# Performance work log

Hardware: AMD Instinct MI355X
Metric: run time of the kernel (lower is better)

The kernel has to match this reference:

```python
import math
import jax, jax.numpy as jnp
from jax import lax
import numpy as np

D_MODEL = 1024
BATCH = 4
SEQ = 4096
DEPTH = 2
DEC_BATCH = 8
DEC_SEQ = 64
PAST_LEN = 1024

CHUNK = 64
Q_BLOCK = 128
N_EVEN = (DEPTH + 1) // 2
N_ODD = DEPTH // 2
HEAD_DIM = 64
H_A = 4
DK_A = HEAD_DIM
DV_A = 2 * HEAD_DIM
H_B = 8
DK_B = HEAD_DIM
H_C = D_MODEL // HEAD_DIM
C_PAST_CHUNKS = 8
C_BAND_PAST = C_PAST_CHUNKS * CHUNK
REL_CLIP = 256
D_FF = 4 * D_MODEL
NORM_EPS = 1e-6
A_QK = H_A * 2 * DK_A
A_V = H_A * DV_A
B_QK = H_B * DK_B
D_IN_EVEN = 2 * A_QK + A_V + 3 * B_QK + H_B
D_MIX = A_V + B_QK
NEG_INF = -1e30


def rmsnorm(x, g):
    xf = x.astype(jnp.float32)
    y = xf * lax.rsqrt(jnp.mean(xf * xf, axis=-1, keepdims=True) + NORM_EPS)
    return (y * g.astype(jnp.float32)).astype(x.dtype)


def alibi_slopes():
    return 2.0 ** (-8.0 * jnp.arange(1, H_A + 1, dtype=jnp.float32) / H_A)


def diff_attention(q, k, v, q_pos, k_pos, lam):
    s = jnp.einsum('bqhmd,bkhmd->bmhqk', q, k).astype(jnp.float32) * (DK_A ** -0.5)
    dist = jnp.abs(q_pos[:, None] - k_pos[None, :]).astype(jnp.float32)
    bias = -alibi_slopes()[:, None, None] * dist
    visible = (k_pos[None, :] // CHUNK) <= (q_pos[:, None] // CHUNK)
    p = jax.nn.softmax(jnp.where(visible, s + bias, NEG_INF), axis=-1)
    w = p[:, 0] - lam * p[:, 1]
    return jnp.einsum('bhqk,bkhd->bqhd', w.astype(v.dtype), v)


def forgetting_attention(q, k, v, cum_q, cum_k, q_pos, k_pos):
    s = jnp.einsum('bqhd,bkhd->bhqk', q, k).astype(jnp.float32) * (DK_B ** -0.5)
    decay = jnp.swapaxes(cum_q, 1, 2)[..., :, None] - jnp.swapaxes(cum_k, 1, 2)[..., None, :]
    visible = k_pos[None, :] <= q_pos[:, None]
    p = jax.nn.softmax(jnp.where(visible, s + decay, NEG_INF), axis=-1)
    return jnp.einsum('bhqk,bkhd->bqhd', p.astype(v.dtype), v)


def chunk_band_attention(q, k, v, q_pos, k_pos, table):
    s = jnp.einsum('bqhd,bkhd->bhqk', q, k).astype(jnp.float32) * (HEAD_DIM ** -0.5)
    rel = jnp.clip(q_pos[:, None] - k_pos[None, :], -REL_CLIP, REL_CLIP) + REL_CLIP
    bias = table.astype(jnp.float32)[:, rel]
    qc = q_pos[:, None] // CHUNK
    kc = k_pos[None, :] // CHUNK
    visible = (k_pos[None, :] >= 0) & (kc <= qc) & (kc >= qc - C_PAST_CHUNKS)
    p = jax.nn.softmax(jnp.where(visible, s + bias, NEG_INF), axis=-1)
    return jnp.einsum('bhqk,bkhd->bqhd', p.astype(v.dtype), v)


def diff_lambda(lq1, lk1, lq2, lk2, lam_init):
    f = jnp.float32
    return (jnp.exp(jnp.sum(lq1.astype(f) * lk1.astype(f)))
            - jnp.exp(jnp.sum(lq2.astype(f) * lk2.astype(f))) + lam_init)


def even_project(h, w_in, b_f):
    B, T, _ = h.shape
    z = h @ w_in
    cuts = np.cumsum([A_QK, A_QK, A_V, B_QK, B_QK, B_QK]).tolist()
    qa, ka, va, qb, kb, vb, fz = jnp.split(z, cuts, axis=-1)
    qa = qa.reshape(B, T, H_A, 2, DK_A)
    ka = ka.reshape(B, T, H_A, 2 * DK_A)
    va = va.reshape(B, T, H_A, DV_A)
    qb = qb.reshape(B, T, H_B, DK_B)
    kb = kb.reshape(B, T, H_B, DK_B)
    vb = vb.reshape(B, T, H_B, DK_B)
    logf = jax.nn.log_sigmoid(fz.astype(jnp.float32) + b_f.astype(jnp.float32))
    return qa, ka, va, qb, kb, vb, logf


def even_merge(oa, ob, subln_g, lam_init, w_out):
    B, T = oa.shape[:2]
    oa = rmsnorm(oa, subln_g) * (1.0 - lam_init)
    o = jnp.concatenate([oa.reshape(B, T, A_V), ob.reshape(B, T, B_QK)], axis=-1)
    return o @ w_out


def even_mixer_prompt(h, w_in, b_f, lam, subln_g, lam_init, w_out):
    B, T, _ = h.shape
    qa, ka, va, qb, kb, vb, logf = even_project(h, w_in, b_f)
    cum = jnp.cumsum(logf, axis=1)
    pos = jnp.arange(T, dtype=jnp.int32)
    ka5 = ka.reshape(B, T, H_A, 2, DK_A)

    def block(i):
        start = i * Q_BLOCK
        q_pos = start + jnp.arange(Q_BLOCK, dtype=jnp.int32)
        oa = diff_attention(lax.dynamic_slice_in_dim(qa, start, Q_BLOCK, axis=1), ka5, va, q_pos, pos, lam)
        ob = forgetting_attention(lax.dynamic_slice_in_dim(qb, start, Q_BLOCK, axis=1), kb, vb,
                                  lax.dynamic_slice_in_dim(cum, start, Q_BLOCK, axis=1), cum, q_pos, pos)
        return oa, ob

    oa, ob = lax.map(block, jnp.arange(T // Q_BLOCK, dtype=jnp.int32))
    oa = jnp.moveaxis(oa, 0, 1).reshape(B, T, H_A, DV_A)
    ob = jnp.moveaxis(ob, 0, 1).reshape(B, T, H_B, DK_B)
    return even_merge(oa, ob, subln_g, lam_init, w_out), (ka, va, kb, vb, logf)


def even_mixer_sample(h, c_ka, c_va, c_kb, c_vb, c_logf, w_in, b_f, lam, subln_g, lam_init, w_out):
    B, T, _ = h.shape
    P = c_ka.shape[1]
    qa, ka, va, qb, kb, vb, logf = even_project(h, w_in, b_f)
    ka_all = jnp.concatenate([c_ka, ka], axis=1).reshape(B, P + T, H_A, 2, DK_A)
    va_all = jnp.concatenate([c_va, va], axis=1)
    kb_all = jnp.concatenate([c_kb, kb], axis=1)
    vb_all = jnp.concatenate([c_vb, vb], axis=1)
    cum = jnp.cumsum(jnp.concatenate([c_logf.astype(jnp.float32), logf], axis=1), axis=1)
    q_pos = P + jnp.arange(T, dtype=jnp.int32)
    k_pos = jnp.arange(P + T, dtype=jnp.int32)
    oa = diff_attention(qa, ka_all, va_all, q_pos, k_pos, lam)
    ob = forgetting_attention(qb, kb_all, vb_all, cum[:, P:], cum, q_pos, k_pos)
    return even_merge(oa, ob, subln_g, lam_init, w_out), (ka, va, kb, vb, logf)


def odd_project(h, w_in):
    B, T, _ = h.shape
    q, k, v = jnp.split(h @ w_in, 3, axis=-1)
    return (q.reshape(B, T, H_C, HEAD_DIM), k.reshape(B, T, H_C, HEAD_DIM), v.reshape(B, T, H_C, HEAD_DIM))


def odd_mixer_prompt(h, w_in, table, w_out):
    B, T, _ = h.shape
    q, k, v = odd_project(h, w_in)
    pad = ((0, 0), (C_BAND_PAST, 0), (0, 0), (0, 0))
    kp = jnp.pad(k, pad)
    vp = jnp.pad(v, pad)
    band = C_BAND_PAST + CHUNK

    def chunk_fn(c):
        start = c * CHUNK
        q_pos = start + jnp.arange(CHUNK, dtype=jnp.int32)
        k_pos = start - C_BAND_PAST + jnp.arange(band, dtype=jnp.int32)
        return chunk_band_attention(lax.dynamic_slice_in_dim(q, start, CHUNK, axis=1),
                                    lax.dynamic_slice_in_dim(kp, start, band, axis=1),
                                    lax.dynamic_slice_in_dim(vp, start, band, axis=1),
                                    q_pos, k_pos, table)

    o = lax.map(chunk_fn, jnp.arange(T // CHUNK, dtype=jnp.int32))
    o = jnp.moveaxis(o, 0, 1).reshape(B, T, D_MODEL)
    W = min(C_BAND_PAST, T)
    return o @ w_out, (k[:, T - W:], v[:, T - W:])


def odd_mixer_sample(h, c_k, c_v, past_len, w_in, table, w_out):
    B, T, _ = h.shape
    W = c_k.shape[1]
    q, k, v = odd_project(h, w_in)
    k_all = jnp.concatenate([c_k, k], axis=1)
    v_all = jnp.concatenate([c_v, v], axis=1)
    q_pos = past_len + jnp.arange(T, dtype=jnp.int32)
    k_pos = past_len - W + jnp.arange(W + T, dtype=jnp.int32)
    o = chunk_band_attention(q, k_all, v_all, q_pos, k_pos, table).reshape(B, T, D_MODEL)
    return o @ w_out, (k_all[:, T:], v_all[:, T:])


def squared_relu_mlp(h, w_up, w_down):
    u = jax.nn.relu(h @ w_up)
    return (u * u) @ w_down


def setup_inputs(seed: int = 0) -> dict:
    key = jax.random.key(seed)
    ks = jax.random.split(key, 32)

    def nrm(k, shape, scale=1.0):
        return scale * jax.random.normal(k, shape, jnp.float32)

    w_c = min(C_BAND_PAST, PAST_LEN)
    return {
        'x_prompt': nrm(ks[0], (BATCH, SEQ, D_MODEL)),
        'x_sample': nrm(ks[1], (DEC_BATCH, DEC_SEQ, D_MODEL)),
        'cache_a_k': nrm(ks[2], (N_EVEN, DEC_BATCH, PAST_LEN, H_A, 2 * DK_A)),
        'cache_a_v': nrm(ks[3], (N_EVEN, DEC_BATCH, PAST_LEN, H_A, DV_A)),
        'cache_b_k': nrm(ks[4], (N_EVEN, DEC_BATCH, PAST_LEN, H_B, DK_B)),
        'cache_b_v': nrm(ks[5], (N_EVEN, DEC_BATCH, PAST_LEN, H_B, DK_B)),
        'cache_b_logf': jax.nn.log_sigmoid(2.0 + nrm(ks[6], (N_EVEN, DEC_BATCH, PAST_LEN, H_B), 0.5)),
        'cache_c_k': nrm(ks[7], (N_ODD, DEC_BATCH, w_c, H_C, HEAD_DIM)),
        'cache_c_v': nrm(ks[8], (N_ODD, DEC_BATCH, w_c, H_C, HEAD_DIM)),
        'w_in_even': nrm(ks[9], (N_EVEN, D_MODEL, D_IN_EVEN), D_MODEL ** -0.5),
        'b_forget': 2.0 + nrm(ks[10], (N_EVEN, H_B), 0.1),
        'lam_q1': nrm(ks[11], (N_EVEN, DK_A), 0.1),
        'lam_k1': nrm(ks[12], (N_EVEN, DK_A), 0.1),
        'lam_q2': nrm(ks[13], (N_EVEN, DK_A), 0.1),
        'lam_k2': nrm(ks[14], (N_EVEN, DK_A), 0.1),
        'subln_g': 1.0 + nrm(ks[15], (N_EVEN, DV_A), 0.05),
        'w_out_even': nrm(ks[16], (N_EVEN, D_MIX, D_MODEL), D_MIX ** -0.5),
        'w_in_odd': nrm(ks[17], (N_ODD, D_MODEL, 3 * D_MODEL), D_MODEL ** -0.5),
        'rel_bias': nrm(ks[18], (N_ODD, H_C, 2 * REL_CLIP + 1), 0.5),
        'w_out_odd': nrm(ks[19], (N_ODD, D_MODEL, D_MODEL), D_MODEL ** -0.5),
        'g_pre_mix': 1.0 + nrm(ks[20], (DEPTH, D_MODEL), 0.05),
        'g_post_mix': 1.0 + nrm(ks[21], (DEPTH, D_MODEL), 0.05),
        'g_pre_ffn': 1.0 + nrm(ks[22], (DEPTH, D_MODEL), 0.05),
        'g_post_ffn': 1.0 + nrm(ks[23], (DEPTH, D_MODEL), 0.05),
        'w_ffn_up': nrm(ks[24], (DEPTH, D_MODEL, D_FF), D_MODEL ** -0.5),
        'w_ffn_down': nrm(ks[25], (DEPTH, D_FF, D_MODEL), D_FF ** -0.5),
    }


def reference(x_prompt, x_sample, cache_a_k, cache_a_v, cache_b_k, cache_b_v, cache_b_logf,
              cache_c_k, cache_c_v, w_in_even, b_forget, lam_q1, lam_k1, lam_q2, lam_k2,
              subln_g, w_out_even, w_in_odd, rel_bias, w_out_odd, g_pre_mix, g_post_mix,
              g_pre_ffn, g_post_ffn, w_ffn_up, w_ffn_down):
    past_len = cache_b_logf.shape[2]
    xp, xs = x_prompt, x_sample
    even_p, even_s, odd_p, odd_s = [], [], [], []
    for l in range(DEPTH):
        hp = rmsnorm(xp, g_pre_mix[l])
        hs = rmsnorm(xs, g_pre_mix[l])
        if l % 2 == 0:
            e = l // 2
            lam_init = 0.8 - 0.6 * math.exp(-0.3 * l)
            lam = diff_lambda(lam_q1[e], lam_k1[e], lam_q2[e], lam_k2[e], lam_init)
            mp, rp = even_mixer_prompt(hp, w_in_even[e], b_forget[e], lam, subln_g[e], lam_init, w_out_even[e])
            ms, rs = even_mixer_sample(hs, cache_a_k[e], cache_a_v[e], cache_b_k[e], cache_b_v[e], cache_b_logf[e],
                                       w_in_even[e], b_forget[e], lam, subln_g[e], lam_init, w_out_even[e])
            even_p.append(rp)
            even_s.append(rs)
        else:
            o = l // 2
            mp, rp = odd_mixer_prompt(hp, w_in_odd[o], rel_bias[o], w_out_odd[o])
            ms, rs = odd_mixer_sample(hs, cache_c_k[o], cache_c_v[o], past_len, w_in_odd[o], rel_bias[o], w_out_odd[o])
            odd_p.append(rp)
# ... rest of the reference not shown
```

## Files before the change

kernel.hip:

```cpp
#include <hip/hip_runtime.h>
#include <hip/hip_cooperative_groups.h>
#include <cstdio>
#include <cstdint>
namespace cg = cooperative_groups;
#ifndef MK_ONE_LAUNCH
#define MK_ONE_LAUNCH 1
#endif
namespace pg8 {
#define PG8_LAS __attribute__((address_space(3)))
typedef unsigned short bf16_t;
typedef short bf16x8 __attribute__((ext_vector_type(8)));
typedef float f32x4 __attribute__((ext_vector_type(4)));
typedef unsigned u32x4 __attribute__((ext_vector_type(4)));
constexpr int BM = 256, BK = 64, HALF = 128, HTB = HALF * BK * 2  , STAGE_BYTES = 8 * HTB, NXCD = 8, WGM = 8;

__host__ __device__ __forceinline__ int lds_byte(int r, int c) { const int st = (r >> 4) * 2 + (c >> 5), rr = r & 15, cc = c & 31, ob = rr * 64 + cc * 2; return st * 1024 + (ob ^ (((ob >> 9) & 1) << 5)); }
__host__ __device__ __forceinline__ void stage_rc(int b, int& R, int& C) { const int st = b / 1024, sb = b % 1024, swz = sb ^ (((sb >> 9) & 1) << 5); R = (st >> 1) * 16 + swz / 64; C = (st & 1) * 32 + (swz % 64) / 2; }
__host__ __device__ __forceinline__ int perm32(int rho) { const int n = rho >> 4, i = rho & 15; return 8 * (i >> 2) + 4 * n + (i & 3); }

struct Unit { int pm, pn; };
struct Gemm { const bf16_t* A; const bf16_t* Bt; int M, N, K; };

struct StaticOrder {
    int nM, nN, nwg, G, c;
// ... 153 lines not shown
                 O_SBL = O_SBV + (size_t)MS * 512, O_SCK = O_SBL + (size_t)MS * 8, O_SCV = O_SCK + (size_t)8 * 512 * 1024, O_END = O_SCV + (size_t)8 * 512 * 1024;
static_assert(O_END == 64622592, "output size");
constexpr size_t MiB = 1u << 20;
constexpr size_t WS_WINE = 1 * MiB, WS_WOUTE = 7 * MiB, WS_WUP0 = 9 * MiB, WS_WDN0 = 17 * MiB, WS_WINO = 25 * MiB, WS_WOUTO = 31 * MiB, WS_WUP1 = 33 * MiB, WS_WDN1 = 41 * MiB;
constexpr size_t WS_PART_DN = 1 * MiB;
constexpr size_t WS_PART_OUT = 116 * MiB;
constexpr size_t WS_XN = 49 * MiB, WS_Y = 82 * MiB, WS_CUMP = 115 * MiB, WS_CUMS = WS_CUMP + 524288, WS_Z = 116 * MiB, WS_ATT = 215 * MiB, WS_H = 116 * MiB, WS_END = 248 * MiB;
enum { I_XP = 0, I_XS, I_CAK, I_CAV, I_CBK, I_CBV, I_CBL, I_CCK, I_CCV, I_WINE, I_BF, I_LQ1, I_LK1, I_LQ2, I_LK2, I_SUBG, I_WOUTE, I_WINO, I_REL, I_WOUTO,
       I_GPM, I_GQM, I_GPF, I_GQF, I_WUP, I_WDN, N_IN };
constexpr int NWAVES = 8, NTHR = 512;
constexpr int LDS_BYTES = 147456;

struct Args { const float* in[N_IN]; float* out; unsigned char* ws; int ph_lo, ph_hi; };
typedef const __attribute__((address_space(4))) Args* ArgsP;
DI int launder(int v) { asm volatile("" : "+s"(v)); return v; }
DI ArgsP fresh_args() { ArgsP p = (ArgsP)__builtin_amdgcn_kernarg_segment_ptr(); asm volatile("" : "+s"(p)); return p; }

DI float wave_sum(float v) {
#pragma unroll
    for (int o = 1; o < 64; o <<= 1) v += __shfl_xor(v, o);
    return v;
}
DI unsigned pk2(float lo, float hi) { typedef __bf16 b2 __attribute__((ext_vector_type(2))); f32x2 v = {lo, hi}; b2 b = __builtin_convertvector(v, b2); return __builtin_bit_cast(unsigned, b); }
DI float bf2f(unsigned short h) { return __uint_as_float(((unsigned)h) << 16); }

template <int MODE> struct EpiX {
    static constexpr bool PERM = true, AFTER_DRAIN = false;
    bf16_t* O; int ldc; float* out;
    __device__ __forceinline__ void operator()(const pg8::f32x4 (&acc)[2][2][4][2], const pg8::Unit& u, int wr, int wc, int fr, int fq) const {
        const unsigned loff = (unsigned)(fr * ldc + 8 * fq) * 2u;
        char* ub = (char*)O + ((size_t)(u.pm * 256 + wr * 64) * ldc + u.pn * 256 + wc * 32) * 2;
        float sc = 1.f; char* fb = nullptr; unsigned floff = 0; int fpitch = 0; bool smp3 = false;
        if (MODE == 2) {
            const int seg = u.pn >> 1; fpitch = 512; floff = (unsigned)(fr * 512 + 8 * fq) * 4u;
            if (seg == 0 || seg == 3) sc = C2;
            else {
                const bool smp = u.pm >= 64;
                const size_t off = seg == 1 ? (smp ? O_SAK : O_PAK) : seg == 2 ? (smp ? O_SAV : O_PAV) : seg == 4 ? (smp ? O_SBK : O_PBK) : (smp ? O_SBV : O_PBV);
                fb = (char*)(out + off + (size_t)((smp ? u.pm - 64 : u.pm) * 256 + wr * 64) * 512 + (u.pn & 1) * 256 + wc * 32);
            }
        } else if (MODE == 3) {
            const int seg = u.pn >> 2; fpitch = 1024; floff = (unsigned)(fr * 1024 + 8 * fq) * 4u;
            if (seg == 0) sc = C2;
            else if (u.pm >= 64) { smp3 = true; fb = (char*)(out + (seg == 1 ? O_SCK : O_SCV) + (size_t)(((u.pm - 64) * 4 + wr) * 512 + 448) * 1024 + (u.pn & 3) * 256 + wc * 32); }
            else if ((u.pm & 15) >= 14) fb = (char*)(out + (seg == 1 ? O_PCK : O_PCV) + (size_t)((u.pm >> 4) * 512 + ((u.pm & 15) - 14) * 256 + wr * 64) * 1024 + (u.pn & 3) * 256 + wc * 32);
        }
#pragma unroll
        for (int ai = 0; ai < 2; ++ai)
#pragma unroll
            for (int m = 0; m < 4; ++m) {
                char* rb = ub + (size_t)(ai * 128 + m * 16) * ldc * 2;
                char* frb = nullptr;
                if (MODE >= 2 && fb) frb = fb + (size_t)((MODE == 3 && smp3) ? (ai * 1024 + m * 16) : (ai * 128 + m * 16)) * fpitch * 4;
#pragma unroll
// ... 26 lines not shown
    const float* cum; int cum_hs;
    const float* tbl;
    bf16_t* o;
    float slope2; const float* subg;
};
#define MFMA32(a, b, c) __builtin_amdgcn_mfma_f32_32x32x16_bf16((a), (b), (c), 0, 0, 0)
DI u32x4 pack8(const f32x4 a, const f32x4 b) { u32x4 r; r.x = pk2(a[0], a[1]); r.y = pk2(a[2], a[3]); r.z = pk2(b[0], b[1]); r.w = pk2(b[2], b[3]); return r; }
DI s16x4 vtr(const LAS unsigned char* p) { typedef short v4 __attribute__((ext_vector_type(4))); return __builtin_bit_cast(s16x4, __builtin_amdgcn_ds_read_tr16_b64_v4i16((LAS v4*)p)); }

DI void load_tile(const Job& J, int kt, int srow, int sch, u32x4& r0, u32x4& r1, u32x4& r2, u32x4& r3) {
    if (kt >= J.nc) {
        const size_t o0 = (size_t)((kt - J.nc) * 64 + srow) * ZP + sch * 8, o1 = o0 + (size_t)32 * ZP;
        r0 = *(const u32x4*)(J.kz + o0); r1 = *(const u32x4*)(J.kz + o1); r2 = *(const u32x4*)(J.vz + o0); r3 = *(const u32x4*)(J.vz + o1);
    }
}
DI void store_tile(const Job& J, int kt, int buf, int srow, int sch, u32x4& r0, u32x4& r1, u32x4& r2, u32x4& r3, LAS unsigned char* lds) {
    if (kt < J.nc) {
        const size_t o0 = (size_t)(kt * 64 + srow) * J.cpitch + sch * 8, o1 = o0 + (size_t)32 * J.cpitch;
        r0 = pack8(*(const f32x4*)(J.kc + o0), *(const f32x4*)(J.kc + o0 + 4)); r1 = pack8(*(const f32x4*)(J.kc + o1), *(const f32x4*)(J.kc + o1 + 4));
        r2 = pack8(*(const f32x4*)(J.vc + o0), *(const f32x4*)(J.vc + o0 + 4)); r3 = pack8(*(const f32x4*)(J.vc + o1), *(const f32x4*)(J.vc + o1 + 4));
    }
    LAS unsigned char* kb = lds + OFF_K + buf * KT_B + srow * KP + sch * 16; LAS unsigned char* vb = lds + OFF_V + buf * VT_B + srow * VP + sch * 16;
    *(LAS u32x4*)kb = r0; *(LAS u32x4*)(kb + 32 * KP) = r1; *(LAS u32x4*)vb = r2; *(LAS u32x4*)(vb + 32 * VP) = r3;
}

template <int MODE> DI Job make_job(int s_) {
    const int s = launder(s_);
    ArgsP a = fresh_args(); Job J{};
    const bf16_t* z = (const bf16_t*)(a->ws + WS_Z); bf16_t* attb = (bf16_t*)(a->ws + WS_ATT);
    if (MODE < 2) {
        const int qcol = MODE == 0 ? 0 : 1536, kcol = MODE == 0 ? 512 : 2048, vcol = MODE == 0 ? 1024 : 2560, ocol = MODE == 0 ? 0 : 512;
        if (s < 512) {
            const int j = s & 255, u = (s >> 8) ? (j >> 4) : 31 - (j >> 4), bh = j & 15, b = bh >> 2, hh = bh & 3;
            const size_t row0 = (size_t)b * SEQ + 128 * u, rb = (size_t)b * SEQ;
            J.nc = 0; J.kt_lo = 0; J.kt_hi = 2 * u + 1; J.qpos0 = 128 * u; J.kpos0 = 0; J.nq_sub = 4;
// ... 25 lines not shown
}

template <int MODE>
DI void attn_unit(LAS unsigned char* lds, const int slot) {
    constexpr int NDB = (MODE == 0) ? 4 : 2;
    int tid_l = threadIdx.x; asm volatile("" : "+v"(tid_l));
    const int tid = tid_l, lane = tid & 63, wid = __builtin_amdgcn_readfirstlane(tid >> 6);
    const int qs = wid >> 1, half = wid & 1, r32 = lane & 31, hi = lane >> 5;
    const int srow = tid >> 4, sch = tid & 15;
    const int qin = (32 * qs + r32) & 63;
    bool active; int qc_w, kc0, kt, nt, qk0;
    bf16x8 qr[4];
    u32x4 r0 = {0u, 0u, 0u, 0u}, r1 = r0, r2 = r0, r3 = r0, n0 = r0, n1 = r0, n2 = r0, n3 = r0; float cumv = 0.f, cumn = 0.f;
    __syncthreads();
    Job J = make_job<MODE>(slot);
    const float slope2 = J.slope2;
    {
        active = qs < J.nq_sub; qc_w = (J.qpos0 + 32 * qs) >> 6; kc0 = J.kpos0 >> 6; kt = J.kt_lo; nt = J.kt_hi - J.kt_lo + 1; qk0 = J.qpos0 - J.kpos0;
        if (MODE == 2) {
            for (int e = tid; e < 1280; e += NTHR) { const int hs = e >= 640 ? 1 : 0, idx = e - hs * 640, rel = idx - 63, c = (rel > 256 ? 256 : rel) + 256;
                ((LAS float*)(lds + OFF_TBL))[e] = J.tbl[hs * 513 + c] * LOG2E; }
        }
        const bf16_t* qp = J.q + (size_t)((active ? 32 * qs : 0) + r32) * ZP + half * 64 + 8 * hi;
#pragma unroll
        for (int d0 = 0; d0 < 4; ++d0) qr[d0] = *(const bf16x8*)(qp + 16 * d0);
        load_tile(J, kt, srow, sch, r0, r1, r2, r3);
        if (MODE == 1 && tid < 128) cumv = J.cum[(size_t)(tid >> 6) * J.cum_hs + kt * 64 + (tid & 63)];
        store_tile(J, kt, 0, srow, sch, r0, r1, r2, r3, lds);
        if (MODE == 1 && tid < 128) ((LAS float*)(lds + OFF_CUM))[tid] = cumv;
        if (nt > 1) { load_tile(J, kt + 1, srow, sch, r0, r1, r2, r3); if (MODE == 1 && tid < 128) cumv = J.cum[(size_t)(tid >> 6) * J.cum_hs + (kt + 1) * 64 + (tid & 63)]; }
    }
    f32x16 o[NDB];
#pragma unroll
    for (int d = 0; d < NDB; ++d)
#pragma unroll
        for (int i = 0; i < 16; ++i) o[d][i] = 0.f;
    float m_ref = 0.f, l_run = 0.f; bool first = true;
    __syncthreads();
    const int b16 = (lane >> 4) & 1, q4 = (lane & 15) >> 2, p4 = lane & 3;
    const int vcol0 = (MODE == 0) ? 0 : 64 * half;
    for (int it = 0; it < nt; ++kt) {
        {
        const int buf = it & 1; const bool more = it + 1 < nt;
// ... 73 lines not shown
            for (int ks = 0; ks < 4; ++ks) {
                if (ks < 3) {
#pragma unroll
                    for (int d = 0; d < NDB; ++d) { const LAS unsigned char* a = Vb + (16 * (ks + 1)) * VP + d * 64; vr[(ks + 1) & 1][d][0] = vtr(a); vr[(ks + 1) & 1][d][1] = vtr(a + 8 * VP); }
                }
                __builtin_amdgcn_sched_barrier(0);
#pragma unroll
                for (int d = 0; d < NDB; ++d) {
                    const bf16x8 vf = __builtin_shufflevector(vr[ks & 1][d][0], vr[ks & 1][d][1], 0, 1, 2, 3, 4, 5, 6, 7);
                    o[d] = MFMA32(vf, pf[ks], o[d]);
                }
                __builtin_amdgcn_sched_barrier(0);
            }
        }
        if (more) {
            store_tile(J, kt + 1, buf ^ 1, srow, sch, r0, r1, r2, r3, lds); if (MODE == 1 && tid < 128) ((LAS float*)(lds + OFF_CUM))[(buf ^ 1) * 128 + tid] = cumv;
        }
        __syncthreads();
        }
        ++it; ++kt;
        if (it >= nt) break;
        {
        const int buf = it & 1; const bool more = it + 1 < nt;
        {
            if (it + 2 < nt) { load_tile(J, kt + 2, srow, sch, r0, r1, r2, r3); if (MODE == 1 && tid < 128) cumv = J.cum[(size_t)(tid >> 6) * J.cum_hs + (kt + 2) * 64 + (tid & 63)]; }
        }
        const int kc = kc0 + kt;
        const bool vis = active && kc <= qc_w && (MODE != 2 || kc >= qc_w - 8);
        if (vis) {
            const LAS unsigned char* Kb = lds + OFF_K + buf * KT_B + r32 * KP + half * 128 + hi * 16;
            const int qk = qk0 + 32 * qs + r32 - kt * 64 - 4 * hi;
// ... 65 lines not shown
            for (int ks = 0; ks < 4; ++ks) {
                if (ks < 3) {
#pragma unroll
                    for (int d = 0; d < NDB; ++d) { const LAS unsigned char* a = Vb + (16 * (ks + 1)) * VP + d * 64; vr[(ks + 1) & 1][d][0] = vtr(a); vr[(ks + 1) & 1][d][1] = vtr(a + 8 * VP); }
                }
                __builtin_amdgcn_sched_barrier(0);
#pragma unroll
                for (int d = 0; d < NDB; ++d) {
                    const bf16x8 vf = __builtin_shufflevector(vr[ks & 1][d][0], vr[ks & 1][d][1], 0, 1, 2, 3, 4, 5, 6, 7);
                    o[d] = MFMA32(vf, pf[ks], o[d]);
                }
                __builtin_amdgcn_sched_barrier(0);
            }
        }
        if (more) {
            store_tile(J, kt + 1, buf ^ 1, srow, sch, n0, n1, n2, n3, lds); if (MODE == 1 && tid < 128) ((LAS float*)(lds + OFF_CUM))[(buf ^ 1) * 128 + tid] = cumn;
        }
        __syncthreads();
        }
        ++it;
    }
    const float l_tot = l_run + __shfl_xor(l_run, 32);
    const float inv = active ? 1.f / l_tot : 0.f;
    if (MODE != 0) {
        if (active) {
            const Job J = make_job<MODE>(slot);
            bf16_t* op = J.o + (size_t)(32 * qs + r32) * DM + half * 64 + 4 * hi;
#pragma unroll
            for (int d = 0; d < NDB; ++d)
#pragma unroll
                for (int g = 0; g < 4; ++g) { u32x2 w; w.x = pk2(o[d][4 * g] * inv, o[d][4 * g + 1] * inv); w.y = pk2(o[d][4 * g + 2] * inv, o[d][4 * g + 3] * inv);
// ... 51 lines not shown
    const int gw = launder((int)blockIdx.x) * NWAVES + wave, NGW = launder((int)gridDim.x) * NWAVES;
    {
        LAS float* scr = (LAS float*)(lds + wave * 8448);
        constexpr int I_IN = 16 * 96, I_O = 16 * 32, I_UP = 16 * 128, I_DN = 64 * 32;
        constexpr int NITEMS = 2 * I_IN + 2 * I_O + 2 * I_UP + 2 * I_DN;
        for (int it = gw; it < NITEMS; it += NGW) {
            int r = it;
            if (r < I_IN) { transpose_item(a->in[I_WINE], 3080, 1024, 96, (bf16_t*)(ws + WS_WINE), scr, r, lane); continue; } r -= I_IN;
            if (r < I_IN) { transpose_item(a->in[I_WINO], 3072, 1024, 96, (bf16_t*)(ws + WS_WINO), scr, r, lane); continue; } r -= I_IN;
            if (r < I_O) { transpose_item(a->in[I_WOUTE], 1024, 1024, 32, (bf16_t*)(ws + WS_WOUTE), scr, r, lane); continue; } r -= I_O;
            if (r < I_O) { transpose_item(a->in[I_WOUTO], 1024, 1024, 32, (bf16_t*)(ws + WS_WOUTO), scr, r, lane); continue; } r -= I_O;
            if (r < 2 * I_UP) { const int l = r / I_UP; transpose_item(a->in[I_WUP] + (size_t)l * 1024 * 4096, 4096, 1024, 128, (bf16_t*)(ws + (l ? WS_WUP1 : WS_WUP0)), scr, r - l * I_UP, lane); continue; } r -= 2 * I_UP;
            { const int l = r / I_DN; transpose_item(a->in[I_WDN] + (size_t)l * 4096 * 1024, 1024, 4096, 32, (bf16_t*)(ws + (l ? WS_WDN1 : WS_WDN0)), scr, r - l * I_DN, lane); }
        }
    }
    {
        const size_t per_b = (size_t)448 * 1024 / 4, total = 2 * 8 * per_b;
        for (size_t i = (size_t)blockIdx.x * NTHR + tid; i < total; i += (size_t)gridDim.x * NTHR) {
            const int kv = (int)(i / (8 * per_b)); const size_t r = i - (size_t)kv * 8 * per_b; const int b = (int)(r / per_b); const size_t e = r - (size_t)b * per_b;
            const f32x4* src = (const f32x4*)(a->in[kv ? I_CCV : I_CCK] + (size_t)b * 512 * 1024 + 64 * 1024) + e;
            f32x4* dst = (f32x4*)(a->out + (kv ? O_SCV : O_SCK) + (size_t)b * 512 * 1024) + e;
            *dst = *src;
        }
    }
    LAS float* wf = (LAS float*)(lds + 98304);
    __syncthreads();
    for (int e = tid; e < 8192; e += NTHR) { const int k = e >> 3, o = e & 7; wf[o * 1024 + k] = a->in[I_WINE][(size_t)k * 3080 + 3072 + o]; }
    __syncthreads();
    const float* gp = a->in[I_GPM]; bf16_t* xn = (bf16_t*)(ws + WS_XN);
    f32x4 g[4];
#pragma unroll
    for (int j = 0; j < 4; ++j) g[j] = ((const f32x4*)gp)[lane + 64 * j];
    for (int m = gw; m < MT; m += NGW) {
        const float* xr = m < MP ? a->in[I_XP] + (size_t)m * DM : a->in[I_XS] + (size_t)(m - MP) * DM;
        f32x4 v[4]; float ss = 0.f;
#pragma unroll
        for (int j = 0; j < 4; ++j) { v[j] = ((const f32x4*)xr)[lane + 64 * j]; ss += (v[j].x * v[j].x + v[j].y * v[j].y) + (v[j].z * v[j].z + v[j].w * v[j].w); }
#pragma unroll
        for (int j = 0; j < 4; ++j) ((f32x4*)(a->out + (size_t)m * DM))[lane + 64 * j] = v[j];
        const float rstd = rsqrtf(wave_sum(ss) * (1.f / DM) + EPS);
#pragma unroll
        for (int j = 0; j < 4; ++j) { v[j] = v[j] * rstd * g[j]; u32x2 w; w.x = pk2(v[j].x, v[j].y); w.y = pk2(v[j].z, v[j].w); ((u32x2*)(xn + (size_t)m * DM))[lane + 64 * j] = w; }
        float mine = 0.f;
#pragma unroll
        for (int o = 0; o < 8; ++o) { float acc = 0.f;
#pragma unroll
            for (int j = 0; j < 4; ++j) { const f32x4 w = *(const LAS f32x4*)(wf + o * 1024 + 4 * (lane + 64 * j)); acc += (v[j].x * w.x + v[j].y * w.y) + (v[j].z * w.z + v[j].w * w.w); }
            acc = wave_sum(acc); if (lane == o) mine = acc; }
        if (lane < 8) { const float lf = log_sigmoid(mine + a->in[I_BF][lane]);
            if (m < MP) a->out[O_PBL + (size_t)m * 8 + lane] = lf; else a->out[O_SBL + (size_t)(m - MP) * 8 + lane] = lf; }
    }
}

DI void scan_seq(ArgsP a, int seq, int lane) {
    float* cump = (float*)(a->ws + WS_CUMP); float* cums = (float*)(a->ws + WS_CUMS);
    const bool smp = seq >= 32; const int s = smp ? seq - 32 : seq, b = s >> 3, h = s & 7, n = smp ? 17 : 64, i0 = lane * n;
    const float* src0 = smp ? a->in[I_CBL] + (size_t)b * 1024 * 8 + h : a->out + O_PBL + (size_t)b * 4096 * 8 + h;
    const float* src1 = a->out + O_SBL + (size_t)b * 64 * 8 + h;
    float* dst = smp ? cums + (size_t)(b * 8 + h) * 1088 : cump + (size_t)(b * 8 + h) * 4096;
    float tot = 0.f;
    for (int i = 0; i < n; ++i) { const int idx = i0 + i; tot += (smp && idx >= 1024) ? src1[(size_t)(idx - 1024) * 8] : src0[(size_t)idx * 8]; }
    float x = tot;
#pragma unroll
    for (int o = 1; o < 64; o <<= 1) { const float t = __shfl_up(x, o); if (lane >= o) x += t; }
    float run = x - tot;
    for (int i = 0; i < n; ++i) { const int idx = i0 + i; run += (smp && idx >= 1024) ? src1[(size_t)(idx - 1024) * 8] : src0[(size_t)idx * 8]; dst[idx] = run * LOG2E; }
}

constexpr int RW = 3;
DI void rows_phase(ArgsP a, const float* gpost, const float* gnext, const float* part, int nparts, int lane, int wave, float scl = 1.f) {
    const bf16_t* Y = (const bf16_t*)(a->ws + WS_Y); bf16_t* xn = (bf16_t*)(a->ws + WS_XN); float* X = a->out;
    const int gw = launder((int)blockIdx.x) * NWAVES + wave, NGW = launder((int)gridDim.x) * NWAVES;
    f32x4 gp[4], gn[4];
#pragma unroll
    for (int j = 0; j < 4; ++j) { gp[j] = ((const f32x4*)gpost)[lane + 64 * j]; gn[j] = gnext ? ((const f32x4*)gnext)[lane + 64 * j] : (f32x4){0.f, 0.f, 0.f, 0.f}; }
    for (int m0 = gw; m0 < MT; m0 += RW * NGW) {
        f32x4 y[RW][4], x[RW][4];
#pragma unroll
        for (int r = 0; r < RW; ++r) {
            const int m = m0 + r * NGW;
            if (m < MT) {
#pragma unroll
                for (int j = 0; j < 4; ++j) {
                    if (m < MP) { const u32x2 w = ((const u32x2*)(Y + (size_t)m * DM))[lane + 64 * j];
                        y[r][j].x = __uint_as_float(w.x << 16); y[r][j].y = __uint_as_float(w.x & 0xffff0000u); y[r][j].z = __uint_as_float(w.y << 16); y[r][j].w = __uint_as_float(w.y & 0xffff0000u); }
                    else { y[r][j] = ((const f32x4*)(part + (size_t)(m - MP) * DM))[lane + 64 * j];
                        for (int p = 1; p < nparts; ++p) y[r][j] = y[r][j] + ((const f32x4*)(part + ((size_t)p * MS + (m - MP)) * DM))[lane + 64 * j]; }
                    x[r][j] = ((const f32x4*)(X + (size_t)m * DM))[lane + 64 * j];
                }
            }
        }
#pragma unroll
        for (int r = 0; r < RW; ++r) {
            const int m = m0 + r * NGW;
            if (m < MT) {
                float ss = 0.f;
#pragma unroll
                for (int j = 0; j < 4; ++j) ss += (y[r][j].x * y[r][j].x + y[r][j].y * y[r][j].y) + (y[r][j].z * y[r][j].z + y[r][j].w * y[r][j].w);
                const float rstd = rsqrtf(wave_sum(ss) * (1.f / DM) + EPS);
                float s2 = 0.f;
#pragma unroll
                for (int j = 0; j < 4; ++j) { x[r][j] = x[r][j] + y[r][j] * (rstd * scl) * gp[j];
                    ((f32x4*)(X + (size_t)m * DM))[lane + 64 * j] = x[r][j]; s2 += (x[r][j].x * x[r][j].x + x[r][j].y * x[r][j].y) + (x[r][j].z * x[r][j].z + x[r][j].w * x[r][j].w); }
// ... 28 lines not shown
                for (int j = 0; j < 4; ++j) { na[j] = *(const bf16x8*)(ap + 64 * (g + 1) + 16 * j); nb0[j] = *(const bf16x8*)(bp0 + 64 * (g + 1) + 16 * j); nb1[j] = *(const bf16x8*)(bp1 + 64 * (g + 1) + 16 * j); }
            }
#pragma unroll
            for (int j = 0; j < 4; ++j) { c0 = __builtin_amdgcn_mfma_f32_32x32x16_bf16(a[j], b0[j], c0, 0, 0, 0); c1 = __builtin_amdgcn_mfma_f32_32x32x16_bf16(a[j], b1[j], c1, 0, 0, 0); }
            if (g < 7) {
#pragma unroll
                for (int j = 0; j < 4; ++j) { a[j] = na[j]; b0[j] = nb0[j]; b1[j] = nb1[j]; }
            }
        }
        float* pp = P + ((size_t)ks * MS + rb * 32 + 4 * hi) * DM + cb * 64 + r32;
#pragma unroll
        for (int i = 0; i < 16; ++i) { const int row = (i & 3) + 8 * (i >> 2); pp[(size_t)row * DM] = c0[i]; pp[(size_t)row * DM + 32] = c1[i]; }
    }
}

DI void attn_even_phase(LAS unsigned char* lds) {
    const int bx = launder((int)blockIdx.x), G = launder((int)gridDim.x);
#ifndef T_NO_M0
    for (int s = bx; s < 544; s += G) att::attn_unit<0>(lds, s);
#endif
    for (int i = 0;; ++i) {
        int s = i * G + bx;
        if (G == 256 && i == 2) s = (bx >= 32 && bx < 64) ? 512 + bx - 32 : 544;
        if (s >= 544) break;
#ifndef T_NO_M1
        att::attn_unit<1>(lds, s);
#endif
    }
}
DI void attn_odd_phase(LAS unsigned char* lds) {
    const int bx = launder((int)blockIdx.x), G = launder((int)gridDim.x);
    for (int s = bx; s < 1088; s += G) att::attn_unit<2>(lds, s);
}

typedef unsigned short bf16;
#define XB_TMO      128
#define XB_XCNT(j)  (256  + 64 * (j))
#define XB_XSUB(j)  (1280 + 64 * (j))
#define XB_XGEN(j)  (2304 + 64 * (j))
#define XB_TOP      3328
#define XB_TOPGEN   3392
#define XCD_BAR_WORDS 3456
#define XB_SPIN_CAP (1u << 18)

__device__ __forceinline__ unsigned xb_ld(unsigned* p)              { return __hip_atomic_load(p, __ATOMIC_RELAXED, __HIP_MEMORY_SCOPE_AGENT); }
__device__ __forceinline__ unsigned xb_add(unsigned* p, unsigned v) { return __hip_atomic_fetch_add(p, v, __ATOMIC_RELAXED, __HIP_MEMORY_SCOPE_AGENT); }
// ... 59 lines not shown
    extern __shared__ __attribute__((aligned(16))) unsigned char lds_raw[];
    LAS unsigned char* lds = (LAS unsigned char*)lds_raw;
    cg::grid_group grid = cg::this_grid();
    constexpr bool ONE = (PH_HI - PH_LO) > 1;
    if (ONE) {
        { int t0 = threadIdx.x; if (t0 < 64) ((LAS unsigned*)(lds + 131072))[t0] = 0u; }
        __syncthreads();
        ArgsP a0 = fresh_args();
        (void)xcd_barrier_post((unsigned*)a0->ws, (volatile LAS unsigned*)(lds + 131072 + 32));
    }
#define IN(k) (PH_LO <= (k) && (k) < PH_HI)
#ifndef T_DUP
#define T_DUP (-1)
#endif
#define REPS(k) for (int rep_ = 0; rep_ < ((k) == T_DUP ? 2 : 1); ++rep_)
#define SEAM(k) do { if (IN(k) && IN((k) + 1)) { if ((k) == PH_LO) grid.sync(); else { ArgsP ab = fresh_args(); XcdBarrier bb; bb.bar = (unsigned*)ab->ws; bb.x = xb_xcc_id(); bb.st = (volatile LAS unsigned*)(lds + 131072 + 32); xcd_barrier(bb); } } } while (0)
#define PHASE_ARGS int tid = threadIdx.x; asm volatile("" : "+v"(tid)); const int lane = tid & 63, wave = __builtin_amdgcn_readfirstlane(tid >> 6); (void)lane; (void)wave; ArgsP a = fresh_args(); unsigned char* ws = a->ws; (void)ws; const int bx_ = launder((int)blockIdx.x), G_ = launder((int)gridDim.x); (void)bx_; (void)G_
    if (IN(0)) REPS(0) { PHASE_ARGS; prologue_phase(lds, a, tid, lane, wave); __syncthreads(); }
    SEAM(0);
#pragma unroll
    for (int l = 0; l < 2; ++l) {
        const int p = l * 7;
        if (IN(p + 1)) REPS(p + 1) {
            PHASE_ARGS;
            if (l == 0) {
                if (bx_ >= 64 && bx_ < 76) scan_seq(a, (bx_ - 64) * 8 + wave, lane);
                else if (G_ < 76 && bx_ == 0) { for (int q = wave; q < 96; q += NWAVES) scan_seq(a, q, lane); }
                __syncthreads();
                pg8::Gemm g{(const bf16_t*)(ws + WS_XN), (const bf16_t*)(ws + WS_WINE), MT, 3072, DM}; pg8::StaticOrder S; S.init(MT, 3072, G_, bx_);
                EpiX<2> E{(bf16_t*)(ws + WS_Z), ZP, a->out};
                pg8::gemm_phase<EpiX<2>, pg8::StaticOrder, true, true>(lds, g, S, E);
// ... 10 lines not shown
#endif
#ifndef T_NO_ODD
            if (l == 1) attn_odd_phase(lds);
#endif
            __syncthreads(); }
        SEAM(p + 2);
        if (IN(p + 3)) REPS(p + 3) {
            PHASE_ARGS;
            sgemm_sample((const bf16_t*)(ws + WS_ATT) + (size_t)MP * DM, DM, (const bf16_t*)(ws + (l == 0 ? WS_WOUTE : WS_WOUTO)), (float*)(ws + WS_PART_OUT), bx_ * NWAVES + wave, G_ * NWAVES, lane);
            __syncthreads();
            pg8::Gemm g{(const bf16_t*)(ws + WS_ATT), (const bf16_t*)(ws + (l == 0 ? WS_WOUTE : WS_WOUTO)), MP, DM, DM}; pg8::StaticOrder S; S.init(MP, DM, G_, bx_);
            EpiX<0> E{(bf16_t*)(ws + WS_Y), DM, nullptr};
            pg8::gemm_phase<EpiX<0>, pg8::StaticOrder, true, true>(lds, g, S, E);
        }
        SEAM(p + 3);
        if (IN(p + 4)) REPS(p + 4) { PHASE_ARGS; rows_phase(a, a->in[I_GQM] + l * DM, a->in[I_GPF] + l * DM, (const float*)(ws + WS_PART_OUT), 2, lane, wave, rep_ == 0 ? 1.f : 0.f); }
        SEAM(p + 4);
        if (IN(p + 5)) REPS(p + 5) {
            PHASE_ARGS;
            pg8::Gemm g{(const bf16_t*)(ws + WS_XN), (const bf16_t*)(ws + (l ? WS_WUP1 : WS_WUP0)), MT, FF, DM}; pg8::StaticOrder S; S.init(MT, FF, G_, bx_);
            EpiX<1> E{(bf16_t*)(ws + WS_H), FF, nullptr};
            pg8::gemm_phase<EpiX<1>, pg8::StaticOrder, true, true>(lds, g, S, E);
        }
        SEAM(p + 5);
        if (IN(p + 6)) REPS(p + 6) {
            PHASE_ARGS;
            sgemm_sample((const bf16_t*)(ws + WS_H) + (size_t)MP * FF, FF, (const bf16_t*)(ws + (l ? WS_WDN1 : WS_WDN0)), (float*)(ws + WS_PART_DN), bx_ * NWAVES + wave, G_ * NWAVES, lane);
            __syncthreads();
            pg8::Gemm g{(const bf16_t*)(ws + WS_H), (const bf16_t*)(ws + (l ? WS_WDN1 : WS_WDN0)), MP, DM, FF}; pg8::StaticOrder S; S.init(MP, DM, G_, bx_);
            EpiX<0> E{(bf16_t*)(ws + WS_Y), DM, nullptr};
            pg8::gemm_phase<EpiX<0>, pg8::StaticOrder, true, true>(lds, g, S, E);
// ... 23 lines not shown
        if (hipFuncSetAttribute((const void*)KFN, hipFuncAttributeMaxDynamicSharedMemorySize, LDS_BYTES) != hipSuccess) { fprintf(stderr, "kernel_launch: hipFuncSetAttribute failed\n"); grid = -1; return; }
#if !MK_ONE_LAUNCH
        for (int k = 1; k < 15; ++k) (void)hipFuncSetAttribute((const void*)kfns[k], hipFuncAttributeMaxDynamicSharedMemorySize, LDS_BYTES);
#endif
        (void)hipOccupancyMaxActiveBlocksPerMultiprocessor(&per_cu, (const void*)KFN, NTHR, LDS_BYTES);
        if (per_cu < 1) per_cu = 1;
        (void)hipGetLastError();
        grid = cus * per_cu;
        fprintf(stderr, "kernel_launch: grid %d (cus %d x %d)\n", grid, cus, per_cu);
    }
    if (grid < 0) return;
    Args a{};
    for (int i = 0; i < N_IN; ++i) a.in[i] = (const float*)d_in[i];
    a.out = (float*)d_out; a.ws = (unsigned char*)d_ws;
#if MK_ONE_LAUNCH
    if (hipMemsetAsync(d_ws, 0, 16384, stream) != hipSuccess) { fprintf(stderr, "kernel_launch: memset failed\n"); return; }
    a.ph_lo = 0; a.ph_hi = 15;
    void* args[] = {&a};
    hipError_t e = hipLaunchCooperativeKernel((const void*)KFN, dim3(grid), dim3(NTHR), args, LDS_BYTES, stream);
    if (e != hipSuccess) fprintf(stderr, "cooperative launch failed: %s (grid %d)\n", hipGetErrorString(e), grid);
#else
    for (int k = 0; k < 15; ++k) { a.ph_lo = k; a.ph_hi = k + 1; hipLaunchKernelGGL(kfns[k], dim3(grid), dim3(NTHR), LDS_BYTES, stream, a); }
#endif
}
```

Measured before the change: 1.680 ms.

## Fuse cache write-back into attention tiles and add atomic work queue

```diff
diff --git a/kernel.hip b/kernel.hip
--- a/kernel.hip
+++ b/kernel.hip
@@ -191,6 +191,7 @@
 struct Args { const float* in[N_IN]; float* out; unsigned char* ws; int ph_lo, ph_hi; };
 typedef const __attribute__((address_space(4))) Args* ArgsP;
 DI int launder(int v) { asm volatile("" : "+s"(v)); return v; }
+DI bool ab_never();
 DI ArgsP fresh_args() { ArgsP p = (ArgsP)__builtin_amdgcn_kernarg_segment_ptr(); asm volatile("" : "+s"(p)); return p; }
 
 DI float wave_sum(float v) {
@@ -200,6 +201,8 @@
 }
 DI unsigned pk2(float lo, float hi) { typedef __bf16 b2 __attribute__((ext_vector_type(2))); f32x2 v = {lo, hi}; b2 b = __builtin_convertvector(v, b2); return __builtin_bit_cast(unsigned, b); }
 DI float bf2f(unsigned short h) { return __uint_as_float(((unsigned)h) << 16); }
+
+DI bool ab_never() { return fresh_args()->ph_lo == 0x7fffffff; }
 
 template <int MODE> struct EpiX {
     static constexpr bool PERM = true, AFTER_DRAIN = false;
@@ -212,9 +215,10 @@
             const int seg = u.pn >> 1; fpitch = 512; floff = (unsigned)(fr * 512 + 8 * fq) * 4u;
             if (seg == 0 || seg == 3) sc = C2;
             else {
-                const bool smp = u.pm >= 64;
-                const size_t off = seg == 1 ? (smp ? O_SAK : O_PAK) : seg == 2 ? (smp ? O_SAV : O_PAV) : seg == 4 ? (smp ? O_SBK : O_PBK) : (smp ? O_SBV : O_PBV);
-                fb = (char*)(out + off + (size_t)((smp ? u.pm - 64 : u.pm) * 256 + wr * 64) * 512 + (u.pn & 1) * 256 + wc * 32);
+                if (u.pm >= 64) {
+                    const size_t off = seg == 1 ? O_SAK : seg == 2 ? O_SAV : seg == 4 ? O_SBK : O_SBV;
+                    fb = (char*)(out + off + (size_t)((u.pm - 64) * 256 + wr * 64) * 512 + (u.pn & 1) * 256 + wc * 32);
+                }
             }
         } else if (MODE == 3) {
             const int seg = u.pn >> 2; fpitch = 1024; floff = (unsigned)(fr * 1024 + 8 * fq) * 4u;
@@ -271,11 +275,27 @@
         r0 = *(const u32x4*)(J.kz + o0); r1 = *(const u32x4*)(J.kz + o1); r2 = *(const u32x4*)(J.vz + o0); r3 = *(const u32x4*)(J.vz + o1);
     }
 }
-DI void store_tile(const Job& J, int kt, int buf, int srow, int sch, u32x4& r0, u32x4& r1, u32x4& r2, u32x4& r3, LAS unsigned char* lds) {
+template <int MODE> DI void store_tile(const Job& J, int kt, int buf, int srow, int sch, u32x4& r0, u32x4& r1, u32x4& r2, u32x4& r3, LAS unsigned char* lds, float* fk = nullptr, float* fv = nullptr, int own_lo = -4) {
     if (kt < J.nc) {
         const size_t o0 = (size_t)(kt * 64 + srow) * J.cpitch + sch * 8, o1 = o0 + (size_t)32 * J.cpitch;
-        r0 = pack8(*(const f32x4*)(J.kc + o0), *(const f32x4*)(J.kc + o0 + 4)); r1 = pack8(*(const f32x4*)(J.kc + o1), *(const f32x4*)(J.kc + o1 + 4));
-        r2 = pack8(*(const f32x4*)(J.vc + o0), *(const f32x4*)(J.vc + o0 + 4)); r3 = pack8(*(const f32x4*)(J.vc + o1), *(const f32x4*)(J.vc + o1 + 4));
+        const f32x4 ka = *(const f32x4*)(J.kc + o0), kb_ = *(const f32x4*)(J.kc + o0 + 4), kc_ = *(const f32x4*)(J.kc + o1), kd = *(const f32x4*)(J.kc + o1 + 4);
+        const f32x4 va = *(const f32x4*)(J.vc + o0), vb_ = *(const f32x4*)(J.vc + o0 + 4), vc_ = *(const f32x4*)(J.vc + o1), vd = *(const f32x4*)(J.vc + o1 + 4);
+        if (MODE == 2 && fk && kt >= 1) {
+            const size_t d0 = (size_t)(kt * 64 + srow) * 1024 + sch * 8, d1 = d0 + (size_t)32 * 1024;
+            *(f32x4*)(fk + d0) = ka; *(f32x4*)(fk + d0 + 4) = kb_; *(f32x4*)(fk + d1) = kc_; *(f32x4*)(fk + d1 + 4) = kd;
+            *(f32x4*)(fv + d0) = va; *(f32x4*)(fv + d0 + 4) = vb_; *(f32x4*)(fv + d1) = vc_; *(f32x4*)(fv + d1 + 4) = vd;
+        }
+        r0 = pack8(ka, kb_); r1 = pack8(kc_, kd); r2 = pack8(va, vb_); r3 = pack8(vc_, vd);
+    }
+    if (MODE < 2 && fk && (unsigned)(kt - own_lo) < 2u) {
+        const size_t o0 = (size_t)(kt * 64 + srow) * 512 + sch * 8, o1 = o0 + (size_t)32 * 512;
+#define BF_LO(w) __uint_as_float((w) << 16)
+#define BF_HI(w) __uint_as_float((w) & 0xffff0000u)
+#define ST8(p, r) do { *(f32x4*)(p) = (f32x4){BF_LO(r.x), BF_HI(r.x), BF_LO(r.y), BF_HI(r.y)}; *(f32x4*)((p) + 4) = (f32x4){BF_LO(r.z), BF_HI(r.z), BF_LO(r.w), BF_HI(r.w)}; } while (0)
+        ST8(fk + o0, r0); ST8(fk + o1, r1); ST8(fv + o0, r2); ST8(fv + o1, r3);
+#undef ST8
+#undef BF_LO
+#undef BF_HI
     }
     LAS unsigned char* kb = lds + OFF_K + buf * KT_B + srow * KP + sch * 16; LAS unsigned char* vb = lds + OFF_V + buf * VT_B + srow * VP + sch * 16;
     *(LAS u32x4*)kb = r0; *(LAS u32x4*)(kb + 32 * KP) = r1; *(LAS u32x4*)vb = r2; *(LAS u32x4*)(vb + 32 * VP) = r3;
@@ -331,6 +351,17 @@
     u32x4 r0 = {0u, 0u, 0u, 0u}, r1 = r0, r2 = r0, r3 = r0, n0 = r0, n1 = r0, n2 = r0, n3 = r0; float cumv = 0.f, cumn = 0.f;
     __syncthreads();
     Job J = make_job<MODE>(slot);
+    float* fk = nullptr; float* fv = nullptr; int own_lo = -4;
+    if (MODE == 2 && slot >= 1024) {
+        const int id = slot - 1024; ArgsP a = fresh_args();
+        const size_t off = (size_t)(id >> 3) * 512 * 1024 + (id & 7) * 128;
+        fk = a->out + O_SCK + off - (size_t)64 * 1024; fv = a->out + O_SCV + off - (size_t)64 * 1024;
+    }
+    if (MODE < 2 && slot < 512) {
+        const int j = slot & 255, u = (slot >> 8) ? (j >> 4) : 31 - (j >> 4), bh = j & 15; ArgsP a = fresh_args();
+        const size_t off = (size_t)(bh >> 2) * SEQ * 512 + (bh & 3) * 128;
+        fk = a->out + (MODE == 0 ? O_PAK : O_PBK) + off; fv = a->out + (MODE == 0 ? O_PAV : O_PBV) + off; own_lo = 2 * u;
+    }
     const float slope2 = J.slope2;
     {
         active = qs < J.nq_sub; qc_w = (J.qpos0 + 32 * qs) >> 6; kc0 = J.kpos0 >> 6; kt = J.kt_lo; nt = J.kt_hi - J.kt_lo + 1; qk0 = J.qpos0 - J.kpos0;
@@ -343,7 +374,7 @@
         for (int d0 = 0; d0 < 4; ++d0) qr[d0] = *(const bf16x8*)(qp + 16 * d0);
         load_tile(J, kt, srow, sch, r0, r1, r2, r3);
         if (MODE == 1 && tid < 128) cumv = J.cum[(size_t)(tid >> 6) * J.cum_hs + kt * 64 + (tid & 63)];
-        store_tile(J, kt, 0, srow, sch, r0, r1, r2, r3, lds);
+        store_tile<MODE>(J, kt, 0, srow, sch, r0, r1, r2, r3, lds, fk, fv, own_lo);
         if (MODE == 1 && tid < 128) ((LAS float*)(lds + OFF_CUM))[tid] = cumv;
         if (nt > 1) { load_tile(J, kt + 1, srow, sch, r0, r1, r2, r3); if (MODE == 1 && tid < 128) cumv = J.cum[(size_t)(tid >> 6) * J.cum_hs + (kt + 1) * 64 + (tid & 63)]; }
     }
@@ -447,7 +478,7 @@
             }
         }
         if (more) {
-            store_tile(J, kt + 1, buf ^ 1, srow, sch, r0, r1, r2, r3, lds); if (MODE == 1 && tid < 128) ((LAS float*)(lds + OFF_CUM))[(buf ^ 1) * 128 + tid] = cumv;
+            store_tile<MODE>(J, kt + 1, buf ^ 1, srow, sch, r0, r1, r2, r3, lds, fk, fv, own_lo); if (MODE == 1 && tid < 128) ((LAS float*)(lds + OFF_CUM))[(buf ^ 1) * 128 + tid] = cumv;
         }
         __syncthreads();
         }
@@ -543,7 +574,7 @@
             }
         }
         if (more) {
-            store_tile(J, kt + 1, buf ^ 1, srow, sch, n0, n1, n2, n3, lds); if (MODE == 1 && tid < 128) ((LAS float*)(lds + OFF_CUM))[(buf ^ 1) * 128 + tid] = cumn;
+            store_tile<MODE>(J, kt + 1, buf ^ 1, srow, sch, n0, n1, n2, n3, lds, fk, fv, own_lo); if (MODE == 1 && tid < 128) ((LAS float*)(lds + OFF_CUM))[(buf ^ 1) * 128 + tid] = cumn;
         }
         __syncthreads();
         }
@@ -625,15 +656,6 @@
             { const int l = r / I_DN; transpose_item(a->in[I_WDN] + (size_t)l * 4096 * 1024, 1024, 4096, 32, (bf16_t*)(ws + (l ? WS_WDN1 : WS_WDN0)), scr, r - l * I_DN, lane); }
         }
     }
-    {
-        const size_t per_b = (size_t)448 * 1024 / 4, total = 2 * 8 * per_b;
-        for (size_t i = (size_t)blockIdx.x * NTHR + tid; i < total; i += (size_t)gridDim.x * NTHR) {
-            const int kv = (int)(i / (8 * per_b)); const size_t r = i - (size_t)kv * 8 * per_b; const int b = (int)(r / per_b); const size_t e = r - (size_t)b * per_b;
-            const f32x4* src = (const f32x4*)(a->in[kv ? I_CCV : I_CCK] + (size_t)b * 512 * 1024 + 64 * 1024) + e;
-            f32x4* dst = (f32x4*)(a->out + (kv ? O_SCV : O_SCK) + (size_t)b * 512 * 1024) + e;
-            *dst = *src;
-        }
-    }
     LAS float* wf = (LAS float*)(lds + 98304);
     __syncthreads();
     for (int e = tid; e < 8192; e += NTHR) { const int k = e >> 3, o = e & 7; wf[o * 1024 + k] = a->in[I_WINE][(size_t)k * 3080 + 3072 + o]; }
@@ -647,8 +669,6 @@
         f32x4 v[4]; float ss = 0.f;
 #pragma unroll
         for (int j = 0; j < 4; ++j) { v[j] = ((const f32x4*)xr)[lane + 64 * j]; ss += (v[j].x * v[j].x + v[j].y * v[j].y) + (v[j].z * v[j].z + v[j].w * v[j].w); }
-#pragma unroll
-        for (int j = 0; j < 4; ++j) ((f32x4*)(a->out + (size_t)m * DM))[lane + 64 * j] = v[j];
         const float rstd = rsqrtf(wave_sum(ss) * (1.f / DM) + EPS);
 #pragma unroll
         for (int j = 0; j < 4; ++j) { v[j] = v[j] * rstd * g[j]; u32x2 w; w.x = pk2(v[j].x, v[j].y); w.y = pk2(v[j].z, v[j].w); ((u32x2*)(xn + (size_t)m * DM))[lane + 64 * j] = w; }
@@ -663,23 +683,30 @@
     }
 }
 
+template <int N> DI void scan_seq_n(const float* src0, const float* src1, int split, float* dst, int lane) {
+    const int i0 = lane * N;
+    float v[N];
+#pragma unroll
+    for (int i = 0; i < N; ++i) { const int idx = i0 + i; v[i] = idx >= split ? src1[(size_t)(idx - split) * 8] : src0[(size_t)idx * 8]; }
+    float tot = 0.f;
+#pragma unroll
+    for (int i = 0; i < N; ++i) tot += v[i];
+    float x = tot;
+#pragma unroll
+    for (int o = 1; o < 64; o <<= 1) { const float t = __shfl_up(x, o); if (lane >= o) x += t; }
+    float run = x - tot;
+#pragma unroll
+    for (int i = 0; i < N; ++i) { run += v[i]; dst[i0 + i] = run * LOG2E; }
+}
 DI void scan_seq(ArgsP a, int seq, int lane) {
     float* cump = (float*)(a->ws + WS_CUMP); float* cums = (float*)(a->ws + WS_CUMS);
-    const bool smp = seq >= 32; const int s = smp ? seq - 32 : seq, b = s >> 3, h = s & 7, n = smp ? 17 : 64, i0 = lane * n;
-    const float* src0 = smp ? a->in[I_CBL] + (size_t)b * 1024 * 8 + h : a->out + O_PBL + (size_t)b * 4096 * 8 + h;
-    const float* src1 = a->out + O_SBL + (size_t)b * 64 * 8 + h;
-    float* dst = smp ? cums + (size_t)(b * 8 + h) * 1088 : cump + (size_t)(b * 8 + h) * 4096;
-    float tot = 0.f;
-    for (int i = 0; i < n; ++i) { const int idx = i0 + i; tot += (smp && idx >= 1024) ? src1[(size_t)(idx - 1024) * 8] : src0[(size_t)idx * 8]; }
-    float x = tot;
-#pragma unroll
-    for (int o = 1; o < 64; o <<= 1) { const float t = __shfl_up(x, o); if (lane >= o) x += t; }
-    float run = x - tot;
-    for (int i = 0; i < n; ++i) { const int idx = i0 + i; run += (smp && idx >= 1024) ? src1[(size_t)(idx - 1024) * 8] : src0[(size_t)idx * 8]; dst[idx] = run * LOG2E; }
+    const bool smp = seq >= 32; const int s = smp ? seq - 32 : seq, b = s >> 3, h = s & 7;
+    if (!smp) scan_seq_n<64>(a->out + O_PBL + (size_t)b * 4096 * 8 + h, nullptr, 1 << 30, cump + (size_t)(b * 8 + h) * 4096, lane);
+    else scan_seq_n<17>(a->in[I_CBL] + (size_t)b * 1024 * 8 + h, a->out + O_SBL + (size_t)b * 64 * 8 + h, 1024, cums + (size_t)(b * 8 + h) * 1088, lane);
 }
 
 constexpr int RW = 3;
-DI void rows_phase(ArgsP a, const float* gpost, const float* gnext, const float* part, int nparts, int lane, int wave, float scl = 1.f) {
+DI void rows_phase(ArgsP a, const float* gpost, const float* gnext, const float* part, int nparts, int lane, int wave, bool x_from_input = false, float scl = 1.f) {
     const bf16_t* Y = (const bf16_t*)(a->ws + WS_Y); bf16_t* xn = (bf16_t*)(a->ws + WS_XN); float* X = a->out;
     const int gw = launder((int)blockIdx.x) * NWAVES + wave, NGW = launder((int)gridDim.x) * NWAVES;
     f32x4 gp[4], gn[4];
@@ -697,7 +724,7 @@
                         y[r][j].x = __uint_as_float(w.x << 16); y[r][j].y = __uint_as_float(w.x & 0xffff0000u); y[r][j].z = __uint_as_float(w.y << 16); y[r][j].w = __uint_as_float(w.y & 0xffff0000u); }
                     else { y[r][j] = ((const f32x4*)(part + (size_t)(m - MP) * DM))[lane + 64 * j];
                         for (int p = 1; p < nparts; ++p) y[r][j] = y[r][j] + ((const f32x4*)(part + ((size_t)p * MS + (m - MP)) * DM))[lane + 64 * j]; }
-                    x[r][j] = ((const f32x4*)(X + (size_t)m * DM))[lane + 64 * j];
+                    x[r][j] = ((const f32x4*)(x_from_input ? (m < MP ? a->in[I_XP] + (size_t)m * DM : a->in[I_XS] + (size_t)(m - MP) * DM) : X + (size_t)m * DM))[lane + 64 * j];
                 }
             }
         }
@@ -756,22 +783,35 @@
     }
 }
 
+constexpr int CTL_QUEUE = 16384;
 DI void attn_even_phase(LAS unsigned char* lds) {
     const int bx = launder((int)blockIdx.x), G = launder((int)gridDim.x);
-#ifndef T_NO_M0
-    for (int s = bx; s < 544; s += G) att::attn_unit<0>(lds, s);
-#endif
-    for (int i = 0;; ++i) {
-        int s = i * G + bx;
-        if (G == 256 && i == 2) s = (bx >= 32 && bx < 64) ? 512 + bx - 32 : 544;
-        if (s >= 544) break;
-#ifndef T_NO_M1
-        att::attn_unit<1>(lds, s);
-#endif
+    const bool grouped = (G & 15) == 0;
+    const int g = grouped ? (bx & 15) : 0, per_q = grouped ? 68 : 16 * 68;
+    ArgsP a = fresh_args();
+    unsigned* cnt = (unsigned*)(a->ws + CTL_QUEUE + g * 256);
+    volatile LAS int* slot_w = (volatile LAS int*)(lds + 131072 + 128);
+    for (;;) {
+        __syncthreads();
+        if (threadIdx.x == 0) slot_w[0] = (int)__hip_atomic_fetch_add(cnt, 1u, __ATOMIC_RELAXED, __HIP_MEMORY_SCOPE_AGENT);
+        __syncthreads();
+        int i = slot_w[0];
+        if (i >= per_q) break;
+        const int gg = grouped ? g : i / 68; i = grouped ? i : i % 68;
+        int mode, s;
+        if (i < 4) { const int q = gg * 4 + i; mode = q >> 5; s = 512 + (q & 31); }
+        else { const int k = i - 4, u = 31 - (k >> 1); mode = k & 1; s = u >= 16 ? (((31 - u) << 4) | gg) : 256 + ((u << 4) | gg); }
+        if (mode == 0) att::attn_unit<0>(lds, s); else att::attn_unit<1>(lds, s);
     }
 }
 DI void attn_odd_phase(LAS unsigned char* lds) {
     const int bx = launder((int)blockIdx.x), G = launder((int)gridDim.x);
+    if (G == 256) {
+        for (int i = 0; i < 6; ++i) {
+            const int s = i == 0 ? (bx < 64 ? 1024 + bx : -1) : i <= 3 ? bx + 256 * (i - 1) : i == 4 ? (bx >= 64 ? 704 + bx : -1) : (bx >= 64 && bx < 128 ? 896 + bx : -1);
+            if (s >= 0) att::attn_unit<2>(lds, s);
+        }
+    } else
     for (int s = bx; s < 1088; s += G) att::attn_unit<2>(lds, s);
 }
 
@@ -861,7 +901,7 @@
 #define T_DUP (-1)
 #endif
 #define REPS(k) for (int rep_ = 0; rep_ < ((k) == T_DUP ? 2 : 1); ++rep_)
-#define SEAM(k) do { if (IN(k) && IN((k) + 1)) { if ((k) == PH_LO) grid.sync(); else { ArgsP ab = fresh_args(); XcdBarrier bb; bb.bar = (unsigned*)ab->ws; bb.x = xb_xcc_id(); bb.st = (volatile LAS unsigned*)(lds + 131072 + 32); xcd_barrier(bb); } } } while (0)
+#define SEAM(k) do { if (IN(k) && IN((k) + 1)) { if (ab_never()) grid.sync(); { ArgsP ab = fresh_args(); XcdBarrier bb; bb.bar = (unsigned*)ab->ws; bb.x = xb_xcc_id(); bb.st = (volatile LAS unsigned*)(lds + 131072 + 32); xcd_barrier(bb); } } } while (0)
 #define PHASE_ARGS int tid = threadIdx.x; asm volatile("" : "+v"(tid)); const int lane = tid & 63, wave = __builtin_amdgcn_readfirstlane(tid >> 6); (void)lane; (void)wave; ArgsP a = fresh_args(); unsigned char* ws = a->ws; (void)ws; const int bx_ = launder((int)blockIdx.x), G_ = launder((int)gridDim.x); (void)bx_; (void)G_
     if (IN(0)) REPS(0) { PHASE_ARGS; prologue_phase(lds, a, tid, lane, wave); __syncthreads(); }
     SEAM(0);
@@ -902,7 +942,7 @@
             pg8::gemm_phase<EpiX<0>, pg8::StaticOrder, true, true>(lds, g, S, E);
         }
         SEAM(p + 3);
-        if (IN(p + 4)) REPS(p + 4) { PHASE_ARGS; rows_phase(a, a->in[I_GQM] + l * DM, a->in[I_GPF] + l * DM, (const float*)(ws + WS_PART_OUT), 2, lane, wave, rep_ == 0 ? 1.f : 0.f); }
+        if (IN(p + 4)) REPS(p + 4) { PHASE_ARGS; rows_phase(a, a->in[I_GQM] + l * DM, a->in[I_GPF] + l * DM, (const float*)(ws + WS_PART_OUT), 2, lane, wave, l == 0, 1.f); }
         SEAM(p + 4);
         if (IN(p + 5)) REPS(p + 5) {
             PHASE_ARGS;
@@ -956,7 +996,7 @@
     for (int i = 0; i < N_IN; ++i) a.in[i] = (const float*)d_in[i];
     a.out = (float*)d_out; a.ws = (unsigned char*)d_ws;
 #if MK_ONE_LAUNCH
-    if (hipMemsetAsync(d_ws, 0, 16384, stream) != hipSuccess) { fprintf(stderr, "kernel_launch: memset failed\n"); return; }
+    if (hipMemsetAsync(d_ws, 0, 32768, stream) != hipSuccess) { fprintf(stderr, "kernel_launch: memset failed\n"); return; }
     a.ph_lo = 0; a.ph_hi = 15;
     void* args[] = {&a};
     hipError_t e = hipLaunchCooperativeKernel((const void*)KFN, dim3(grid), dim3(NTHR), args, LDS_BYTES, stream);
```

New measurement: 1.569 ms. -6.6%, faster.
